# Kernel tuning notes

Hardware: AMD Instinct MI355X
Metric: run time of the kernel (lower is better)

## Reference

```python
"""Hybrid bidirectional encoder trunk (1 layer) applied to two request groups with shared weights.

Inputs:  x_prompt (BATCH, SEQ, D_MODEL), x_sample (DEC_BATCH, DEC_SEQ, D_MODEL), plus weights.
Outputs: (y_prompt (BATCH, SEQ, D_MODEL), y_sample (DEC_BATCH, DEC_SEQ, D_MODEL)).

Per layer: RMSNorm -> one combined input projection whose columns feed
  branch A: bidirectional S5 diagonal complex state-space layer (associative scan) + GLU to D_MODEL,
  branch B: bidirectional HGRN2 gated linear recurrence with state expansion (chunkwise) + per-head RMSNorm,
            swish output gate, projection to D_MODEL,
  per-channel sigmoid gates (from the same projection) merge the two branches, one output projection,
  residual add; RMSNorm -> PEER product-key single-neuron expert retrieval -> residual add.
Final RMSNorm. 16 learned meta tokens are prepended and dropped from the outputs.
"""
import math
import jax, jax.numpy as jnp
from jax import lax
import numpy as np

D_MODEL = 1024
BATCH = 1
SEQ = 16384
DEPTH = 1
DEC_BATCH = 2
DEC_SEQ = 16384

N_META = 16
EPS = 1e-6
S5_WIDTH = D_MODEL // 2
S5_GROUP = 16
S5_GROUPS = S5_WIDTH // S5_GROUP
S5_STATE = 64
S5_DT_MIN = 0.001
S5_DT_MAX = 0.1
HG_WIDTH = D_MODEL // 2
HG_HEAD_DIM = 128
HG_HEADS = HG_WIDTH // HG_HEAD_DIM
HG_CHUNK = 64
HG_PAD = HG_CHUNK - N_META
PEER_HEADS = 8
PEER_KEYS = 128
PEER_EXPERTS = PEER_KEYS * PEER_KEYS
PEER_QDIM = 256
PEER_HALF = PEER_QDIM // 2
PEER_TOPK = 16
PEER_BLOCK = 256
IN_SIZES = (S5_WIDTH, HG_WIDTH, HG_WIDTH, HG_WIDTH, HG_WIDTH, HG_WIDTH, D_MODEL, D_MODEL)
IN_COLS = S5_WIDTH + 5 * HG_WIDTH + 2 * D_MODEL


def rmsnorm(x, g):
    xf = x.astype(jnp.float32)
    y = xf * lax.rsqrt(jnp.mean(xf * xf, axis=-1, keepdims=True) + EPS) * g.astype(jnp.float32)
    return y.astype(x.dtype)


def _s5_combine(e1, e2):
    a1, b1 = e1
    a2, b2 = e2
    return a1 * a2, a2 * b1 + b2


def s5_mixer(u, lam_re, lam_im, log_step, b_re, b_im, c_re, c_im, d_skip):
    bsz, t, _ = u.shape
    f32 = jnp.float32
    uf = u.astype(f32).reshape(bsz, t, S5_GROUPS, S5_GROUP)
    bu = lax.complex(jnp.einsum('gnc,btgc->btgn', b_re.astype(f32), uf),
                     jnp.einsum('gnc,btgc->btgn', b_im.astype(f32), uf))
    state = None
    for direction in (0, 1):
        lam = lax.complex(lam_re[direction].astype(f32), lam_im[direction].astype(f32))
        step = jnp.exp(log_step[direction].astype(f32))[:, None]
        lam_bar = jnp.exp(lam * step)
        x_in = bu * ((lam_bar - 1.0) / lam)
        a = jnp.broadcast_to(lam_bar, x_in.shape)
        _, xs = lax.associative_scan(_s5_combine, (a, x_in), axis=1, reverse=(direction == 1))
        state = xs if state is None else state + xs
    c_mat = lax.complex(c_re.astype(f32), c_im.astype(f32))
    y = jnp.real(jnp.einsum('gcn,btgn->btgc', c_mat, state)).reshape(bsz, t, S5_WIDTH)
    y = y + d_skip.astype(f32) * u.astype(f32)
    return y.astype(u.dtype)


def hgrn2_chunked(q, log_f, k, v):
    bsz, t, h, dk = q.shape
    dv = v.shape[-1]
    n = t // HG_CHUNK

    def to_chunks(z):
        return z.reshape(bsz, n, HG_CHUNK, h, z.shape[-1]).transpose(1, 0, 3, 2, 4)

    qc, gc, kc, vc = to_chunks(q), to_chunks(log_f), to_chunks(k), to_chunks(v)
    b = jnp.cumsum(gc, axis=3)
    b_last = b[:, :, :, -1:, :]
    q_dec = qc * jnp.exp(b)
    k_inv = kc * jnp.exp(-b)
    k_end = kc * jnp.exp(b_last - b)
    mask = jnp.tril(jnp.ones((HG_CHUNK, HG_CHUNK), dtype=bool))
    scores = jnp.where(mask, jnp.einsum('nbhtd,nbhsd->nbhts', q_dec, k_inv), 0.0)
    o_intra = jnp.einsum('nbhts,nbhsv->nbhtv', scores, vc)
    chunk_kv = jnp.einsum('nbhsd,nbhsv->nbhdv', k_end, vc)
    decay = jnp.exp(b_last[:, :, :, 0, :])

    def step(s_prev, xs):
        q_d, dec, kv = xs
        o = jnp.einsum('bhtd,bhdv->bhtv', q_d, s_prev)
        return dec[..., None] * s_prev + kv, o

    s0 = jnp.zeros((bsz, h, dk, dv), jnp.float32)
    _, o_inter = lax.scan(step, s0, (q_dec, decay, chunk_kv))
    o = o_intra + o_inter
    return o.transpose(1, 0, 3, 2, 4).reshape(bsz, t, h, dv)


def hgrn2_mixer(q_pre, f_fwd, f_bwd, i_in, lb, norm_g):
    bsz, t, _ = q_pre.shape

    def heads(z):
        return z.astype(jnp.float32).reshape(bsz, t, HG_HEADS, HG_HEAD_DIM)

    def pad(z):
        return jnp.pad(z, ((0, 0), (HG_PAD, 0), (0, 0), (0, 0)))

    def flip(z):
        return jnp.flip(z, axis=1)

    q = pad(jax.nn.silu(heads(q_pre)))
    v = pad(heads(i_in))
    lbh = lb.astype(jnp.float32).reshape(HG_HEADS, HG_HEAD_DIM)
    o = None
    for direction, f_pre in enumerate((f_fwd, f_bwd)):
        g = lbh + (1.0 - lbh) * jax.nn.sigmoid(heads(f_pre))
        log_f = pad(jnp.log(g))
        k = pad(1.0 - g)
        if direction == 0:
            od = hgrn2_chunked(q, log_f, k, v)
        else:
            od = flip(hgrn2_chunked(flip(q), flip(log_f), flip(k), flip(v)))
        o = od if o is None else o + od
    o = o[:, HG_PAD:]
    o = o * lax.rsqrt(jnp.mean(o * o, axis=-1, keepdims=True) + EPS)
    return o.reshape(bsz, t, HG_WIDTH) * norm_g.astype(jnp.float32)


def peer(h, w_q, keys, u_tab, v_tab):
    bsz, t, d = h.shape
    flat = h.reshape(-1, d)
    n = flat.shape[0]
    nblk = -(-n // PEER_BLOCK)
    flat = jnp.pad(flat, ((0, nblk * PEER_BLOCK - n), (0, 0))).reshape(nblk, PEER_BLOCK, d)

    def block(hb):
        q = (hb @ w_q).reshape(PEER_BLOCK, PEER_HEADS, 2, PEER_HALF)
        s = jnp.einsum('nhpd,hpkd->nhpk', q, keys).astype(jnp.float32)
        s_top, i_top = lax.top_k(s, PEER_TOPK)
        cand = s_top[:, :, 0, :, None] + s_top[:, :, 1, None, :]
        c_top, c_idx = lax.top_k(cand.reshape(PEER_BLOCK, PEER_HEADS, PEER_TOPK * PEER_TOPK), PEER_TOPK)
        i1 = jnp.take_along_axis(i_top[:, :, 0], c_idx // PEER_TOPK, axis=-1)
        i2 = jnp.take_along_axis(i_top[:, :, 1], c_idx % PEER_TOPK, axis=-1)
        expert = i1 * PEER_KEYS + i2
        gate = jax.nn.softmax(c_top, axis=-1)
        act = jax.nn.gelu(jnp.einsum('nd,nhkd->nhk', hb, u_tab[expert]).astype(jnp.float32), approximate=False)
        return jnp.einsum('nhk,nhkd->nd', (gate * act).astype(hb.dtype), v_tab[expert])

    out = lax.map(block, flat).reshape(-1, d)[:n]
    return out.reshape(bsz, t, d)


def encoder(x, meta, norm1_g, w_in, s5_lam_re, s5_lam_im, s5_log_step, s5_b_re, s5_b_im,
            s5_c_re, s5_c_im, s5_d, w_glu, hg_lb, hg_norm_g, w_hg_out, w_out, norm2_g,
            peer_wq, peer_keys, peer_u, peer_v, final_g):
    bsz = x.shape[0]
    meta_b = jnp.broadcast_to(meta.astype(x.dtype)[None], (bsz, N_META, D_MODEL))
    hs = jnp.concatenate([meta_b, x], axis=1)
    lbs = jnp.cumsum(jax.nn.softmax(hg_lb.astype(jnp.float32), axis=0), axis=0)
    split_at = [int(c) for c in np.cumsum(IN_SIZES)[:-1]]
    for l in range(DEPTH):
        h = rmsnorm(hs, norm1_g[l])
        z = h @ w_in[l]
        u_s5, q_pre, f_fwd, f_bwd, i_in, o_gate, gate_a, gate_b = jnp.split(z, split_at, axis=-1)
        y_s5 = s5_mixer(u_s5, s5_lam_re[l], s5_lam_im[l], s5_log_step[l], s5_b_re[l], s5_b_im[l],
                        s5_c_re[l], s5_c_im[l], s5_d[l])
        ga, gb = jnp.split(jax.nn.gelu(y_s5, approximate=False) @ w_glu[l], 2, axis=-1)
        y_a = ga * jax.nn.sigmoid(gb)
        y_hg = hgrn2_mixer(q_pre, f_fwd, f_bwd, i_in, lbs[l], hg_norm_g[l]) * jax.nn.silu(o_gate.astype(jnp.float32))
        y_b = y_hg.astype(hs.dtype) @ w_hg_out[l]
        mixed = jax.nn.sigmoid(gate_a) * y_a + jax.nn.sigmoid(gate_b) * y_b
        hs = hs + mixed @ w_out[l]
        hs = hs + peer(rmsnorm(hs, norm2_g[l]), peer_wq[l], peer_keys[l], peer_u[l], peer_v[l])
    return rmsnorm(hs, final_g)[:, N_META:]


def setup_inputs(seed: int = 0) -> dict:
    key = jax.random.key(seed)
    ks = jax.random.split(key, 26)
    f32 = jnp.float32

    def nrm(k, shape, s):
        return jax.random.normal(k, shape, f32) * s

    lam_shape = (DEPTH, 2, S5_GROUPS, S5_STATE)
    n_idx = jnp.arange(S5_STATE, dtype=f32)
    log_lo, log_hi = math.log(S5_DT_MIN), math.log(S5_DT_MAX)
    return {
        "x_prompt": nrm(ks[0], (BATCH, SEQ, D_MODEL), 1.0),
        "x_sample": nrm(ks[1], (DEC_BATCH, DEC_SEQ, D_MODEL), 1.0),
        "meta": nrm(ks[2], (N_META, D_MODEL), 1.0),
        "norm1_g": 1.0 + nrm(ks[3], (DEPTH, D_MODEL), 0.01),
        "w_in": nrm(ks[4], (DEPTH, D_MODEL, IN_COLS), D_MODEL ** -0.5),
        "s5_lam_re": -0.5 + nrm(ks[5], lam_shape, 0.01),
        "s5_lam_im": math.pi * n_idx + nrm(ks[6], lam_shape, 0.01),
        "s5_log_step": log_lo + jax.random.uniform(ks[7], (DEPTH, 2, S5_GROUPS), f32) * (log_hi - log_lo),
        "s5_b_re": nrm(ks[8], (DEPTH, S5_GROUPS, S5_STATE, S5_GROUP), (2 * S5_GROUP) ** -0.5),
        "s5_b_im": nrm(ks[9], (DEPTH, S5_GROUPS, S5_STATE, S5_GROUP), (2 * S5_GROUP) ** -0.5),
        "s5_c_re": nrm(ks[10], (DEPTH, S5_GROUPS, S5_GROUP, S5_STATE), S5_STATE ** -0.5),
        "s5_c_im": nrm(ks[11], (DEPTH, S5_GROUPS, S5_GROUP, S5_STATE), S5_STATE ** -0.5),
        "s5_d": nrm(ks[12], (DEPTH, S5_WIDTH), 1.0),
        "w_glu": nrm(ks[13], (DEPTH, S5_WIDTH, 2 * D_MODEL), S5_WIDTH ** -0.5),
        "hg_lb": nrm(ks[14], (DEPTH + 1, HG_WIDTH), 0.1),
        "hg_norm_g": 1.0 + nrm(ks[15], (DEPTH, HG_WIDTH), 0.01),
        "w_hg_out": nrm(ks[16], (DEPTH, HG_WIDTH, D_MODEL), HG_WIDTH ** -0.5),
        "w_out": nrm(ks[17], (DEPTH, D_MODEL, D_MODEL), D_MODEL ** -0.5),
        "norm2_g": 1.0 + nrm(ks[18], (DEPTH, D_MODEL), 0.01),
        "peer_wq": nrm(ks[19], (DEPTH, D_MODEL, PEER_HEADS * PEER_QDIM), D_MODEL ** -0.5),
        "peer_keys": nrm(ks[20], (DEPTH, PEER_HEADS, 2, PEER_KEYS, PEER_HALF), PEER_HALF ** -0.5),
        "peer_u": nrm(ks[21], (DEPTH, PEER_EXPERTS, D_MODEL), D_MODEL ** -0.5),
        "peer_v": nrm(ks[22], (DEPTH, PEER_EXPERTS, D_MODEL), 0.2),
        "final_g": 1.0 + nrm(ks[23], (D_MODEL,), 0.01),
    }


def reference(x_prompt, x_sample, meta, norm1_g, w_in, s5_lam_re, s5_lam_im, s5_log_step, s5_b_re,
              s5_b_im, s5_c_re, s5_c_im, s5_d, w_glu, hg_lb, hg_norm_g, w_hg_out, w_out, norm2_g,
              peer_wq, peer_keys, peer_u, peer_v, final_g):
    y_prompt = encoder(x_prompt, meta, norm1_g, w_in, s5_lam_re, s5_lam_im, s5_log_step, s5_b_re,
                       s5_b_im, s5_c_re, s5_c_im, s5_d, w_glu, hg_lb, hg_norm_g, w_hg_out, w_out,
                       norm2_g, peer_wq, peer_keys, peer_u, peer_v, final_g)
    y_sample = encoder(x_sample, meta, norm1_g, w_in, s5_lam_re, s5_lam_im, s5_log_step, s5_b_re,
                       s5_b_im, s5_c_re, s5_c_im, s5_d, w_glu, hg_lb, hg_norm_g, w_hg_out, w_out,
                       norm2_g, peer_wq, peer_keys, peer_u, peer_v, final_g)
    return (y_prompt, y_sample)
```

## Files before the change

### kernel.hip

```cpp
#include <hip/hip_runtime.h>
#include <hip/hip_cooperative_groups.h>
#include <cstdio>
#include <cstdint>
#include <cmath>
namespace cg = cooperative_groups;

typedef unsigned short u16;
typedef __attribute__((ext_vector_type(8))) short bf16x8;
typedef __attribute__((ext_vector_type(16))) float f32x16;

#define MFMA32(a, b, c) __builtin_amdgcn_mfma_f32_32x32x16_bf16((a), (b), (c), 0, 0, 0)
#define ROWMAP(r, lane) (((r) & 3) + 8 * ((r) >> 2) + 4 * ((lane) >> 5))

constexpr int TP = 16448;
constexpr int NP = 3 * TP;
constexpr int NCH = 257;
constexpr int NCHT = 771;
constexpr int NR = 49152;
constexpr int ZLD = 2560;
constexpr int NTHR = 512;
constexpr int VSM = 64512;
constexpr int SMEM_BYTES = 256 * 264 * 2;

constexpr size_t OFF_WIN = 0;
// ... 26 lines not shown
  float* out;
  char* ws;
};


__device__ __forceinline__ int tid_() { int v = threadIdx.x; asm volatile("" : "+v"(v)); return v; }
__device__ __forceinline__ int bid_() { int v = blockIdx.x; asm volatile("" : "+s"(v)); return v; }
#define IDX_DECL const int tidx_ = tid_(); const int bidx_ = bid_(); (void)tidx_; (void)bidx_;
typedef __attribute__((ext_vector_type(2))) __bf16 bf16v2_t;
typedef __attribute__((ext_vector_type(2))) float f32v2_t;
__device__ __forceinline__ u16 f2bf(float f) { return __builtin_bit_cast(u16, (__bf16)f); }
__device__ __forceinline__ float bf2f(u16 h) { return __uint_as_float(((unsigned)h) << 16); }
__device__ __forceinline__ unsigned pack2(float a, float b) { f32v2_t v = {a, b}; return __builtin_bit_cast(unsigned, __builtin_convertvector(v, bf16v2_t)); }
__device__ __forceinline__ float lo2f(unsigned u) { return __uint_as_float(u << 16); }
__device__ __forceinline__ float hi2f(unsigned u) { return __uint_as_float(u & 0xFFFF0000u); }
__device__ __forceinline__ float sigm(float x) { return 1.f / (1.f + __expf(-x)); }
__device__ __forceinline__ float silu(float x) { return x / (1.f + __expf(-x)); }
__device__ __forceinline__ float gelu(float x) { return 0.5f * x * (1.f + erff(x * 0.70710678118654752f)); }
__device__ __forceinline__ const float* xrow(const Params& p, int r) {
  return (r < 16384) ? (p.in[0] + (size_t)r * 1024) : (p.in[1] + (size_t)(r - 16384) * 1024);
}
__device__ __forceinline__ float wsum(float v) {
  v += __shfl_xor(v, 1); v += __shfl_xor(v, 2); v += __shfl_xor(v, 4);
  v += __shfl_xor(v, 8); v += __shfl_xor(v, 16); v += __shfl_xor(v, 32);
  return v;
}
__device__ __forceinline__ void ins16(float (&a)[16], float v) {
#pragma unroll
  for (int j = 0; j < 16; j++) { float hi = fmaxf(a[j], v); v = fminf(a[j], v); a[j] = hi; }
}
__device__ __forceinline__ uint4 zero4() { return make_uint4(0u, 0u, 0u, 0u); }

// ... 9 lines not shown
  mt = r * MH + (q % MH); nt = q / MH;
  return r * MH < MT;
}

template <class LA, class LB>
__device__ __forceinline__ void gemm_main(f32x16 (&acc)[2][2], const int K, LA la, LB lb, char* smem, const int tid) {
  u16* sA = (u16*)smem;
  u16* sB = sA + 128 * 72;
  const int lane = tid & 63, w = tid >> 6, wm = w >> 1, wn = w & 1;
#pragma unroll
  for (int i = 0; i < 2; i++)
#pragma unroll
    for (int j = 0; j < 2; j++)
#pragma unroll
      for (int r = 0; r < 16; r++) acc[i][j][r] = 0.f;
  uint4 ra0[4], rb0[4], ra1[4], rb1[4];
#pragma unroll
  for (int i = 0; i < 4; i++) {
    const int id = tid + 256 * i;
    ra0[i] = la(id >> 3, (id & 7) * 8);
    rb0[i] = lb(id >> 3, (id & 7) * 8);
  }
#pragma unroll
  for (int i = 0; i < 4; i++) {
    const int id = tid + 256 * i;
    ra1[i] = la(id >> 3, 64 + (id & 7) * 8);
    rb1[i] = lb(id >> 3, 64 + (id & 7) * 8);
  }
#define GEMM_COMPUTE()                                                                       \
  _Pragma("unroll") for (int kk = 0; kk < 4; kk++) {                                         \
    const int ko = kk * 16 + 8 * (lane >> 5);                                                \
    const bf16x8 a0 = *(const bf16x8*)&sA[(64 * wm + (lane & 31)) * 72 + ko];                \
    const bf16x8 a1 = *(const bf16x8*)&sA[(64 * wm + 32 + (lane & 31)) * 72 + ko];           \
    const bf16x8 b0 = *(const bf16x8*)&sB[(64 * wn + (lane & 31)) * 72 + ko];                \
    const bf16x8 b1 = *(const bf16x8*)&sB[(64 * wn + 32 + (lane & 31)) * 72 + ko];           \
    acc[0][0] = MFMA32(a0, b0, acc[0][0]);                                                   \
    acc[0][1] = MFMA32(a0, b1, acc[0][1]);                                                   \
    acc[1][0] = MFMA32(a1, b0, acc[1][0]);                                                   \
    acc[1][1] = MFMA32(a1, b1, acc[1][1]);                                                   \
  }
  for (int k0 = 0; k0 < K; k0 += 128) {
    __syncthreads();
#pragma unroll
    for (int i = 0; i < 4; i++) {
      const int id = tid + 256 * i;
      const int r = id >> 3, kc = (id & 7) * 8;
      *(uint4*)&sA[r * 72 + kc] = ra0[i];
      *(uint4*)&sB[r * 72 + kc] = rb0[i];
    }
    __syncthreads();
    if (k0 + 128 < K) {
#pragma unroll
      for (int i = 0; i < 4; i++) {
        const int id = tid + 256 * i;
        ra0[i] = la(id >> 3, k0 + 128 + (id & 7) * 8);
        rb0[i] = lb(id >> 3, k0 + 128 + (id & 7) * 8);
      }
    }
    GEMM_COMPUTE()
    __syncthreads();
#pragma unroll
    for (int i = 0; i < 4; i++) {
      const int id = tid + 256 * i;
      const int r = id >> 3, kc = (id & 7) * 8;
      *(uint4*)&sA[r * 72 + kc] = ra1[i];
      *(uint4*)&sB[r * 72 + kc] = rb1[i];
    }
    __syncthreads();
    if (k0 + 192 < K) {
#pragma unroll
      for (int i = 0; i < 4; i++) {
        const int id = tid + 256 * i;
        ra1[i] = la(id >> 3, k0 + 192 + (id & 7) * 8);
        rb1[i] = lb(id >> 3, k0 + 192 + (id & 7) * 8);
      }
    }
    GEMM_COMPUTE()
  }
#undef GEMM_COMPUTE
}


template <class LA, class LB>
__device__ __forceinline__ void gemm512(f32x16 (&acc)[2][4], const int K, LA la, LB lb, char* smem, const int tid) {
  u16* sA = (u16*)smem;
  u16* sB = sA + 256 * 72;
  const int lane = tid & 63, w = tid >> 6, wm = w >> 1, wn = w & 1;
#pragma unroll
  for (int i = 0; i < 2; i++)
#pragma unroll
    for (int j = 0; j < 4; j++)
#pragma unroll
      for (int r = 0; r < 16; r++) acc[i][j][r] = 0.f;
  uint4 ra[4], rb[4];
#pragma unroll
  for (int i = 0; i < 4; i++) {
    const int id = tid + 512 * i;
    ra[i] = la(id >> 3, (id & 7) * 8);
    rb[i] = lb(id >> 3, (id & 7) * 8);
  }
  for (int k0 = 0; k0 < K; k0 += 64) {
    __syncthreads();
#pragma unroll
    for (int i = 0; i < 4; i++) {
      const int id = tid + 512 * i;
      const int r = id >> 3, kc = (id & 7) * 8;
      *(uint4*)&sA[r * 72 + kc] = ra[i];
      *(uint4*)&sB[r * 72 + kc] = rb[i];
    }
    __syncthreads();
    if (k0 + 64 < K) {
#pragma unroll
      for (int i = 0; i < 4; i++) {
        const int id = tid + 512 * i;
        ra[i] = la(id >> 3, k0 + 64 + (id & 7) * 8);
        rb[i] = lb(id >> 3, k0 + 64 + (id & 7) * 8);
      }
    }
#pragma unroll
    for (int kk = 0; kk < 4; kk++) {
      const int ko = kk * 16 + 8 * (lane >> 5);
      const bf16x8 a0 = *(const bf16x8*)&sA[(64 * wm + (lane & 31)) * 72 + ko];
      const bf16x8 a1 = *(const bf16x8*)&sA[(64 * wm + 32 + (lane & 31)) * 72 + ko];
#pragma unroll
      for (int j = 0; j < 4; j++) {
        const bf16x8 b = *(const bf16x8*)&sB[(128 * wn + 32 * j + (lane & 31)) * 72 + ko];
        acc[0][j] = MFMA32(a0, b, acc[0][j]);
        acc[1][j] = MFMA32(a1, b, acc[1][j]);
      }
    }
  }
}
#define STAGE512(Ct, OPEXPR)                                                                \
  _Pragma("unroll") for (int i = 0; i < 2; i++)                                             \
  _Pragma("unroll") for (int j = 0; j < 4; j++)                                             \
  _Pragma("unroll") for (int r = 0; r < 16; r++) {                                          \
    const float v_ = acc[i][j][r];                                                          \
    (Ct)[(64 * ewm + 32 * i + ROWMAP(r, elane)) * 264 + 128 * ewn + 32 * j + (elane & 31)] = f2bf(OPEXPR); \
  }
#define EPI_DECL                                                                            \
  int te = tid; asm volatile("" : "+v"(te));                                                \
  const int elane = te & 63, ewm = te >> 7, ewn = (te >> 6) & 1; (void)elane; (void)ewm; (void)ewn;
__device__ __forceinline__ int prow(int r) { return r + 64 * ((r >> 14) + 1); }

#define STAGE_TILE(Ct, OPEXPR)                                                              \
  __syncthreads();                                                                          \
  _Pragma("unroll") for (int i = 0; i < 2; i++)                                             \
  _Pragma("unroll") for (int j = 0; j < 2; j++)                                             \
  _Pragma("unroll") for (int r = 0; r < 16; r++) {                                          \
    const float v_ = acc[i][j][r];                                                          \
    (Ct)[(64 * wm + 32 * i + ROWMAP(r, lane)) * 136 + 64 * wn + 32 * j + (lane & 31)] = f2bf(OPEXPR); \
  }                                                                                         \
  __syncthreads();

__device__ __forceinline__ uint4 mul8(const uint4 a, const uint4 b) {
  uint4 o;
  o.x = pack2(lo2f(a.x) * lo2f(b.x), hi2f(a.x) * hi2f(b.x));
// ... 5 lines not shown
__device__ __forceinline__ uint4 fma8v(const uint4 a, const uint4 b, const uint4 c) {
  uint4 o;
  o.x = pack2(lo2f(a.x) + lo2f(b.x) * lo2f(c.x), hi2f(a.x) + hi2f(b.x) * hi2f(c.x));
  o.y = pack2(lo2f(a.y) + lo2f(b.y) * lo2f(c.y), hi2f(a.y) + hi2f(b.y) * hi2f(c.y));
  o.z = pack2(lo2f(a.z) + lo2f(b.z) * lo2f(c.z), hi2f(a.z) + hi2f(b.z) * hi2f(c.z));
  o.w = pack2(lo2f(a.w) + lo2f(b.w) * lo2f(c.w), hi2f(a.w) + hi2f(b.w) * hi2f(c.w));
  return o;
}

__device__ __forceinline__ void tconv(const float* __restrict__ src, u16* __restrict__ dst, int K, int N, bool perm) {
  IDX_DECL
  const int items = N * (K >> 3);
  for (int it = bidx_ * NTHR + tidx_; it < items; it += gridDim.x * NTHR) {
    const int np = it % N, k8 = it / N;
    int n = np;
    if (perm) { const int G = np >> 6, wi = np & 63; n = (wi >> 5) * 1024 + G * 32 + (wi & 31); }
    const float* s = src + (size_t)(k8 * 8) * N + n;
    uint4 o;
    o.x = pack2(s[0], s[(size_t)N]);
    o.y = pack2(s[2 * (size_t)N], s[3 * (size_t)N]);
    o.z = pack2(s[4 * (size_t)N], s[5 * (size_t)N]);
    o.w = pack2(s[6 * (size_t)N], s[7 * (size_t)N]);
    *(uint4*)(dst + (size_t)np * K + k8 * 8) = o;
  }
}
__device__ __forceinline__ void pconv(const float* __restrict__ src, u16* __restrict__ dst, size_t n) {
  IDX_DECL
  const size_t items = n >> 3;
  for (size_t it = (size_t)bidx_ * NTHR + tidx_; it < items; it += (size_t)gridDim.x * NTHR) {
    const float4 a = ((const float4*)src)[2 * it], b = ((const float4*)src)[2 * it + 1];
    uint4 o;
// ... 163 lines not shown
__device__ __forceinline__ void ph_g1(const Params& p, int pass, char* smem) {
  IDX_DECL
  const u16* H = (const u16*)(p.ws + OFF_H);
  const u16* W = (const u16*)(p.ws + OFF_WIN) + (size_t)pass * 2560 * 1024;
  u16* Z = (u16*)(p.ws + OFF_ZA);
  u16* YHG = (u16*)(p.ws + OFF_YHG);
  const float* lbp = p.in[14];
  const int tid = tidx_;
  const int MT = pass ? (NR / 256) : ((NP + 255) / 256);
  u16* Ct = (u16*)smem;
  for (int tile = bidx_; tile < MT * 10; tile += gridDim.x) {
    const int ch = tile / (MT * 5), rem = tile - ch * (MT * 5);
    const int mt = rem / 5, nt = ch * 5 + (rem - mt * 5);
    const int n0 = nt * 256;
    const int m0 = pass ? prow(mt * 256) : mt * 256;
    f32x16 acc[2][4];
    auto la = [&](int r, int k) -> uint4 { return *(const uint4*)(H + (size_t)(m0 + r) * 1024 + k); };
    auto lb = [&](int r, int k) -> uint4 { return *(const uint4*)(W + (size_t)(n0 + r) * 1024 + k); };
    gemm512(acc, 1024, la, lb, smem, tid);
    EPI_DECL
    const int nh = n0 + 128 * ewn;
    __syncthreads();
    if (pass == 0) {
      if (nh >= 512 && nh < 1024) {
        STAGE512(Ct, silu(v_))
      } else if (nh >= 1024 && nh < 2048) {
        float lbv[4];
#pragma unroll
        for (int jj = 0; jj < 4; jj++) {
          const int c = (nh + 32 * jj + (elane & 31)) & 511;
          lbv[jj] = 1.f - sigm(lbp[c] - lbp[512 + c]);
        }
        STAGE512(Ct, lbv[j] / (1.f + __expf(v_)))
      } else {
        STAGE512(Ct, v_)
      }
      __syncthreads();
#pragma unroll 4
      for (int q = 0; q < 16; q++) {
        const int id = te + 512 * q, row = id >> 5, c8 = (id & 31) * 8;
        const int gm = m0 + row;
        if (gm < NP) *(uint4*)(Z + (size_t)gm * ZLD + n0 + c8) = *(const uint4*)&Ct[row * 264 + c8];
      }
    } else {
      if (nh < 512) {
        STAGE512(Ct, silu(v_))
      } else {
        STAGE512(Ct, sigm(v_))
      }
      __syncthreads();
      if (n0 < 512) {
#pragma unroll 4
        for (int q = 0; q < 16; q++) {
          const int id = te + 512 * q, row = id >> 5, c8 = (id & 31) * 8;
          uint4* dst = (uint4*)(YHG + (size_t)(m0 + row) * 512 + n0 + c8);
          *dst = mul8(*dst, *(const uint4*)&Ct[row * 264 + c8]);
        }
      } else {
#pragma unroll 4
        for (int q = 0; q < 16; q++) {
          const int id = te + 512 * q, row = id >> 5, c8 = (id & 31) * 8;
          *(uint4*)(Z + (size_t)(m0 + row) * 2048 + (n0 - 512) + c8) = *(const uint4*)&Ct[row * 264 + c8];
        }
      }
    }
  }
}

__device__ __forceinline__ void ph_s5_mpart(const Params& p) {
  IDX_DECL
  const float* KT = (const float*)((char*)p.out + O2_KTAB);
  u16* MC = (u16*)((char*)p.out + O2_MCAT);
  const float* dsk = p.in[12];
  for (int it = bidx_ * NTHR + tidx_; it < 32 * 1024 * 128; it += gridDim.x * NTHR) {
    const int k8 = it & 127, nrow = (it >> 7) & 1023, g = it >> 17;
    const int t = nrow >> 4, c = nrow & 15, s = k8 >> 1, c0 = (k8 & 1) * 8;
    float v[8];
#pragma unroll
    for (int q = 0; q < 8; q++) {
      const int c2 = c0 + q;
// ... 5 lines not shown
    }
    uint4 o; o.x = pack2(v[0], v[1]); o.y = pack2(v[2], v[3]); o.z = pack2(v[4], v[5]); o.w = pack2(v[6], v[7]);
    *(uint4*)(MC + ((size_t)(g * 1024 + nrow)) * 1280 + k8 * 8) = o;
  }
}

__device__ __forceinline__ void ph_s5_egemm(const Params& p, char* smem) {
  IDX_DECL
  const u16* ZA = (const u16*)(p.ws + OFF_ZA);
  const u16* QM = (const u16*)((char*)p.out + O2_QM);
  float* E = (float*)((char*)p.out + O2_E);
  const int tid = tidx_;
  for (int tile = bidx_; tile < 32 * 4; tile += gridDim.x) {
    const int g = tile >> 2, mt = tile & 3;
    const int m0 = mt * 256;
    f32x16 acc[2][4];
    auto la = [&](int r, int k) -> uint4 {
      const int m = m0 + r;
      return (m < NCHT) ? *(const uint4*)(ZA + ((size_t)m * 64 + (k >> 4)) * ZLD + g * 16 + (k & 15)) : zero4();
    };
    auto lb = [&](int r, int k) -> uint4 { return *(const uint4*)(QM + ((size_t)(g * 256 + r)) * 1024 + k); };
    gemm512(acc, 1024, la, lb, smem, tid);
    EPI_DECL
#pragma unroll
    for (int i = 0; i < 2; i++)
#pragma unroll
      for (int j = 0; j < 4; j++)
#pragma unroll
        for (int r = 0; r < 16; r++) {
          const int m = m0 + 64 * ewm + 32 * i + ROWMAP(r, elane);
          const int n = 128 * ewn + 32 * j + (elane & 31);
          if (m < NCHT) E[((size_t)(g * NCHT + m)) * 256 + n] = acc[i][j][r];
        }
  }
}

__device__ __forceinline__ void ph_s5_carry(const Params& p) {
  IDX_DECL
  const float2* PW = (const float2*)((char*)p.out + O2_PW);
  const float* E = (const float*)((char*)p.out + O2_E);
  u16* CY = (u16*)((char*)p.out + O2_CARRY);
  for (int it = bidx_ * NTHR + tidx_; it < 3 * 32 * 2 * 64; it += gridDim.x * NTHR) {
    const int n = it & 63, dir = (it >> 6) & 1, g = (it >> 7) & 31, seq = it >> 12;
    const float2 a = PW[((g * 2 + dir) * 65 + 64) * 64 + n];
    const size_t base = ((size_t)(g * NCHT + seq * NCH)) * 256 + dir * 128 + n;
    float cr = 0.f, ci = 0.f;
    for (int c0 = 0; c0 < 256; c0 += 16) {
// ... 15 lines not shown
    CY[base + (size_t)c * 256] = f2bf(cr); CY[base + (size_t)c * 256 + 64] = f2bf(ci);
  }
}

__device__ __forceinline__ void ph_s5_final(const Params& p, char* smem) {
  IDX_DECL
  const u16* ZA = (const u16*)(p.ws + OFF_ZA);
  const u16* MC = (const u16*)((char*)p.out + O2_MCAT);
  const u16* CY = (const u16*)((char*)p.out + O2_CARRY);
  u16* YS = (u16*)((char*)p.out + O2_YS5);
  const int tid = tidx_;
  u16* Ct = (u16*)smem;
  for (int tile = bidx_; tile < 32 * 3 * 4; tile += gridDim.x) {
    const int nt = tile & 3, seq = (tile >> 2) % 3, g = tile / 12;
    const int mbase = seq * NCH + 1, n0 = nt * 256;
    f32x16 acc[2][4];
    auto la = [&](int r, int k) -> uint4 {
      const int m = mbase + r;
      if (k < 1024) return *(const uint4*)(ZA + ((size_t)m * 64 + (k >> 4)) * ZLD + g * 16 + (k & 15));
      return *(const uint4*)(CY + ((size_t)(g * NCHT + m)) * 256 + (k - 1024));
    };
    auto lb = [&](int r, int k) -> uint4 { return *(const uint4*)(MC + ((size_t)(g * 1024 + n0 + r)) * 1280 + k); };
    gemm512(acc, 1280, la, lb, smem, tid);
    EPI_DECL
    __syncthreads();
    STAGE512(Ct, gelu(v_))
    __syncthreads();
#pragma unroll 4
    for (int q = 0; q < 16; q++) {
      const int id = te + 512 * q, row = id >> 5, c8 = (id & 31) * 8;
      const int m = mbase + row, n = n0 + c8;
      *(uint4*)(YS + ((size_t)m * 64 + (n >> 4)) * 512 + g * 16 + (n & 15)) = *(const uint4*)&Ct[row * 264 + c8];
    }
  }
}

__device__ __forceinline__ void ph_h1(const Params& p, int seq, char* smem0) {
  IDX_DECL
  char* smem = smem0 + (tidx_ >> 8) * VSM;
  u16* VT = (u16*)smem;
// ... 239 lines not shown
      }
  }
}

__device__ __forceinline__ void ph_g2(const Params& p, char* smem) {
  IDX_DECL
  const u16* A = (const u16*)((char*)p.out + O2_YS5);
  const u16* W = (const u16*)(p.ws + OFF_WGLU);
  const u16* ZB = (const u16*)(p.ws + OFF_ZA);
  u16* MIX = (u16*)(p.ws + OFF_H);
  const int tid = tidx_;
  u16* Ct = (u16*)smem;
  for (int tile = bidx_; tile < (NR / 256) * 8; tile += gridDim.x) {
    const int mt = tile >> 3, nt = tile & 7;
    const int m0 = prow(mt * 256), n0 = nt * 256;
    f32x16 acc[2][4];
    auto la = [&](int r, int k) -> uint4 { return *(const uint4*)(A + (size_t)(m0 + r) * 512 + k); };
    auto lb = [&](int r, int k) -> uint4 { return *(const uint4*)(W + (size_t)(n0 + r) * 512 + k); };
    gemm512(acc, 512, la, lb, smem, tid);
    EPI_DECL
    __syncthreads();
#pragma unroll
    for (int i = 0; i < 2; i++)
#pragma unroll
      for (int jj = 0; jj < 2; jj++)
#pragma unroll
        for (int r = 0; r < 16; r++)
          Ct[(64 * ewm + 32 * i + ROWMAP(r, elane)) * 136 + (2 * ewn + jj) * 32 + (elane & 31)] =
              f2bf(acc[i][2 * jj][r] * sigm(acc[i][2 * jj + 1][r]));
    __syncthreads();
    const int cb = n0 >> 1;
#pragma unroll 4
    for (int q = 0; q < 8; q++) {
      const int id = te + 512 * q, row = id >> 4, c8 = (id & 15) * 8;
      const size_t gm = (size_t)(m0 + row);
      *(uint4*)(MIX + gm * 1024 + cb + c8) = mul8(*(const uint4*)(ZB + gm * 2048 + cb + c8), *(const uint4*)&Ct[row * 136 + c8]);
    }
  }
}

__device__ __forceinline__ void ph_g3(const Params& p, char* smem) {
  IDX_DECL
  const u16* A = (const u16*)(p.ws + OFF_YHG);
  const u16* W = (const u16*)(p.ws + OFF_WHG);
  const u16* ZB = (const u16*)(p.ws + OFF_ZA);
  u16* MIX = (u16*)(p.ws + OFF_H);
  const int tid = tidx_;
  u16* Ct = (u16*)smem;
  for (int tile = bidx_; tile < (NR / 256) * 4; tile += gridDim.x) {
    const int mt = tile >> 2, nt = tile & 3;
    const int m0 = prow(mt * 256), n0 = nt * 256;
    f32x16 acc[2][4];
    auto la = [&](int r, int k) -> uint4 { return *(const uint4*)(A + (size_t)(m0 + r) * 512 + k); };
    auto lb = [&](int r, int k) -> uint4 { return *(const uint4*)(W + (size_t)(n0 + r) * 512 + k); };
    gemm512(acc, 512, la, lb, smem, tid);
    EPI_DECL
    __syncthreads();
    STAGE512(Ct, v_)
    __syncthreads();
#pragma unroll 4
    for (int q = 0; q < 16; q++) {
      const int id = te + 512 * q, row = id >> 5, c8 = (id & 31) * 8;
      const size_t gm = (size_t)(m0 + row);
      const int col = n0 + c8;
      uint4* dst = (uint4*)(MIX + gm * 1024 + col);
      *dst = fma8v(*dst, *(const uint4*)(ZB + gm * 2048 + 1024 + col), *(const uint4*)&Ct[row * 264 + c8]);
    }
  }
}

__device__ __forceinline__ void ph_g4(const Params& p, char* smem) {
  IDX_DECL
  const u16* A = (const u16*)(p.ws + OFF_H);
  const u16* W = (const u16*)(p.ws + OFF_WOUT);
  const int tid = tidx_;
  u16* Ct = (u16*)smem;
  for (int tile = bidx_; tile < (NR / 256) * 4; tile += gridDim.x) {
    const int mt = tile >> 2, nt = tile & 3;
    const int r0 = mt * 256, m0 = prow(r0), n0 = nt * 256;
    f32x16 acc[2][4];
    auto la = [&](int r, int k) -> uint4 { return *(const uint4*)(A + (size_t)(m0 + r) * 1024 + k); };
    auto lb = [&](int r, int k) -> uint4 { return *(const uint4*)(W + (size_t)(n0 + r) * 1024 + k); };
    gemm512(acc, 1024, la, lb, smem, tid);
    EPI_DECL
    __syncthreads();
    STAGE512(Ct, v_)
    __syncthreads();
    const float* xb = xrow(p, r0);
#pragma unroll 4
    for (int q = 0; q < 16; q++) {
      const int id = te + 512 * q, row = id >> 5, c8 = (id & 31) * 8;
      const uint4 c = *(const uint4*)&Ct[row * 264 + c8];
      const float4 xa = *(const float4*)(xb + (size_t)row * 1024 + n0 + c8);
      const float4 xc = *(const float4*)(xb + (size_t)row * 1024 + n0 + c8 + 4);
      float* o = p.out + (size_t)(r0 + row) * 1024 + n0 + c8;
      *(float4*)o = make_float4(xa.x + lo2f(c.x), xa.y + hi2f(c.x), xa.z + lo2f(c.y), xa.w + hi2f(c.y));
      *(float4*)(o + 4) = make_float4(xc.x + lo2f(c.z), xc.y + hi2f(c.z), xc.z + lo2f(c.w), xc.w + hi2f(c.w));
    }
  }
}
// ... 252 lines not shown
#pragma unroll
      for (int q = 0; q < 16; q++) ss += acc[q] * acc[q];
      ss = wsum(ss);
      const float rs = rsqrtf(ss * (1.f / 1024.f) + 1e-6f);
      ((float4*)orow)[4 * lane] = make_float4(acc[0] * rs * fg0.x, acc[1] * rs * fg0.y, acc[2] * rs * fg0.z, acc[3] * rs * fg0.w);
      ((float4*)orow)[4 * lane + 1] = make_float4(acc[4] * rs * fg1.x, acc[5] * rs * fg1.y, acc[6] * rs * fg1.z, acc[7] * rs * fg1.w);
      ((float4*)orow)[4 * lane + 2] = make_float4(acc[8] * rs * fg2.x, acc[9] * rs * fg2.y, acc[10] * rs * fg2.z, acc[11] * rs * fg2.w);
      ((float4*)orow)[4 * lane + 3] = make_float4(acc[12] * rs * fg3.x, acc[13] * rs * fg3.y, acc[14] * rs * fg3.z, acc[15] * rs * fg3.w);
    }
  }
}

__global__ void __launch_bounds__(512, 2) mega(Params p) {
  IDX_DECL
  cg::grid_group grid = cg::this_grid();
  extern __shared__ __attribute__((aligned(16))) char smem[];

  if (bidx_ == 0 && tidx_ < 64) ((unsigned*)(p.ws + OFF_CNT))[tidx_] = 0u;
  tconv(p.in[4], (u16*)(p.ws + OFF_WIN), 1024, 5120, false);
  tconv(p.in[13], (u16*)(p.ws + OFF_WGLU), 512, 2048, true);
  tconv(p.in[16], (u16*)(p.ws + OFF_WHG), 512, 1024, false);
  tconv(p.in[17], (u16*)(p.ws + OFF_WOUT), 1024, 1024, false);
  tconv(p.in[19], (u16*)(p.ws + OFF_WQ), 1024, 2048, false);
  pconv(p.in[20], (u16*)(p.ws + OFF_KEYS), 16ull * 128 * 128);
  ph_norm1(p);
  ph_s5_pw(p);
  grid.sync();
  ph_s5_tabs(p);
  ph_g1(p, 0, smem);
  grid.sync();
  ph_s5_mpart(p);
// ... 57 lines not shown
```

Measured before the change: 5.073 ms.

## Rewrite 256x256 GEMM with direct global-to-LDS loads, swizzled LDS, 16x16 MFMA

```diff
diff --git a/kernel.hip b/kernel.hip
--- a/kernel.hip
+++ b/kernel.hip
@@ -64,8 +64,8 @@
 __device__ __forceinline__ unsigned pack2(float a, float b) { f32v2_t v = {a, b}; return __builtin_bit_cast(unsigned, __builtin_convertvector(v, bf16v2_t)); }
 __device__ __forceinline__ float lo2f(unsigned u) { return __uint_as_float(u << 16); }
 __device__ __forceinline__ float hi2f(unsigned u) { return __uint_as_float(u & 0xFFFF0000u); }
-__device__ __forceinline__ float sigm(float x) { return 1.f / (1.f + __expf(-x)); }
-__device__ __forceinline__ float silu(float x) { return x / (1.f + __expf(-x)); }
+__device__ __forceinline__ float sigm(float x) { return __builtin_amdgcn_rcpf(1.f + __expf(-x)); }
+__device__ __forceinline__ float silu(float x) { return x * __builtin_amdgcn_rcpf(1.f + __expf(-x)); }
 __device__ __forceinline__ float gelu(float x) { return 0.5f * x * (1.f + erff(x * 0.70710678118654752f)); }
 __device__ __forceinline__ const float* xrow(const Params& p, int r) {
   return (r < 16384) ? (p.in[0] + (size_t)r * 1024) : (p.in[1] + (size_t)(r - 16384) * 1024);
@@ -105,105 +105,27 @@
     for (int j = 0; j < 2; j++)
 #pragma unroll
       for (int r = 0; r < 16; r++) acc[i][j][r] = 0.f;
-  uint4 ra0[4], rb0[4], ra1[4], rb1[4];
+  uint4 ra[4], rb[4];
 #pragma unroll
   for (int i = 0; i < 4; i++) {
     const int id = tid + 256 * i;
-    ra0[i] = la(id >> 3, (id & 7) * 8);
-    rb0[i] = lb(id >> 3, (id & 7) * 8);
-  }
-#pragma unroll
-  for (int i = 0; i < 4; i++) {
-    const int id = tid + 256 * i;
-    ra1[i] = la(id >> 3, 64 + (id & 7) * 8);
-    rb1[i] = lb(id >> 3, 64 + (id & 7) * 8);
-  }
-#define GEMM_COMPUTE()                                                                       \
-  _Pragma("unroll") for (int kk = 0; kk < 4; kk++) {                                         \
-    const int ko = kk * 16 + 8 * (lane >> 5);                                                \
-    const bf16x8 a0 = *(const bf16x8*)&sA[(64 * wm + (lane & 31)) * 72 + ko];                \
-    const bf16x8 a1 = *(const bf16x8*)&sA[(64 * wm + 32 + (lane & 31)) * 72 + ko];           \
-    const bf16x8 b0 = *(const bf16x8*)&sB[(64 * wn + (lane & 31)) * 72 + ko];                \
-    const bf16x8 b1 = *(const bf16x8*)&sB[(64 * wn + 32 + (lane & 31)) * 72 + ko];           \
-    acc[0][0] = MFMA32(a0, b0, acc[0][0]);                                                   \
-    acc[0][1] = MFMA32(a0, b1, acc[0][1]);                                                   \
-    acc[1][0] = MFMA32(a1, b0, acc[1][0]);                                                   \
-    acc[1][1] = MFMA32(a1, b1, acc[1][1]);                                                   \
-  }
-  for (int k0 = 0; k0 < K; k0 += 128) {
+    ra[i] = la(id >> 3, (id & 7) * 8);
+    rb[i] = lb(id >> 3, (id & 7) * 8);
+  }
+  for (int k0 = 0; k0 < K; k0 += 64) {
     __syncthreads();
 #pragma unroll
     for (int i = 0; i < 4; i++) {
       const int id = tid + 256 * i;
       const int r = id >> 3, kc = (id & 7) * 8;
-      *(uint4*)&sA[r * 72 + kc] = ra0[i];
-      *(uint4*)&sB[r * 72 + kc] = rb0[i];
-    }
-    __syncthreads();
-    if (k0 + 128 < K) {
+      *(uint4*)&sA[r * 72 + kc] = ra[i];
+      *(uint4*)&sB[r * 72 + kc] = rb[i];
+    }
+    __syncthreads();
+    if (k0 + 64 < K) {
 #pragma unroll
       for (int i = 0; i < 4; i++) {
         const int id = tid + 256 * i;
-        ra0[i] = la(id >> 3, k0 + 128 + (id & 7) * 8);
-        rb0[i] = lb(id >> 3, k0 + 128 + (id & 7) * 8);
-      }
-    }
-    GEMM_COMPUTE()
-    __syncthreads();
-#pragma unroll
-    for (int i = 0; i < 4; i++) {
-      const int id = tid + 256 * i;
-      const int r = id >> 3, kc = (id & 7) * 8;
-      *(uint4*)&sA[r * 72 + kc] = ra1[i];
-      *(uint4*)&sB[r * 72 + kc] = rb1[i];
-    }
-    __syncthreads();
-    if (k0 + 192 < K) {
-#pragma unroll
-      for (int i = 0; i < 4; i++) {
-        const int id = tid + 256 * i;
-        ra1[i] = la(id >> 3, k0 + 192 + (id & 7) * 8);
-        rb1[i] = lb(id >> 3, k0 + 192 + (id & 7) * 8);
-      }
-    }
-    GEMM_COMPUTE()
-  }
-#undef GEMM_COMPUTE
-}
-
-
-template <class LA, class LB>
-__device__ __forceinline__ void gemm512(f32x16 (&acc)[2][4], const int K, LA la, LB lb, char* smem, const int tid) {
-  u16* sA = (u16*)smem;
-  u16* sB = sA + 256 * 72;
-  const int lane = tid & 63, w = tid >> 6, wm = w >> 1, wn = w & 1;
-#pragma unroll
-  for (int i = 0; i < 2; i++)
-#pragma unroll
-    for (int j = 0; j < 4; j++)
-#pragma unroll
-      for (int r = 0; r < 16; r++) acc[i][j][r] = 0.f;
-  uint4 ra[4], rb[4];
-#pragma unroll
-  for (int i = 0; i < 4; i++) {
-    const int id = tid + 512 * i;
-    ra[i] = la(id >> 3, (id & 7) * 8);
-    rb[i] = lb(id >> 3, (id & 7) * 8);
-  }
-  for (int k0 = 0; k0 < K; k0 += 64) {
-    __syncthreads();
-#pragma unroll
-    for (int i = 0; i < 4; i++) {
-      const int id = tid + 512 * i;
-      const int r = id >> 3, kc = (id & 7) * 8;
-      *(uint4*)&sA[r * 72 + kc] = ra[i];
-      *(uint4*)&sB[r * 72 + kc] = rb[i];
-    }
-    __syncthreads();
-    if (k0 + 64 < K) {
-#pragma unroll
-      for (int i = 0; i < 4; i++) {
-        const int id = tid + 512 * i;
         ra[i] = la(id >> 3, k0 + 64 + (id & 7) * 8);
         rb[i] = lb(id >> 3, k0 + 64 + (id & 7) * 8);
       }
@@ -213,25 +135,87 @@
       const int ko = kk * 16 + 8 * (lane >> 5);
       const bf16x8 a0 = *(const bf16x8*)&sA[(64 * wm + (lane & 31)) * 72 + ko];
       const bf16x8 a1 = *(const bf16x8*)&sA[(64 * wm + 32 + (lane & 31)) * 72 + ko];
-#pragma unroll
-      for (int j = 0; j < 4; j++) {
-        const bf16x8 b = *(const bf16x8*)&sB[(128 * wn + 32 * j + (lane & 31)) * 72 + ko];
-        acc[0][j] = MFMA32(a0, b, acc[0][j]);
-        acc[1][j] = MFMA32(a1, b, acc[1][j]);
-      }
-    }
-  }
+      const bf16x8 b0 = *(const bf16x8*)&sB[(64 * wn + (lane & 31)) * 72 + ko];
+      const bf16x8 b1 = *(const bf16x8*)&sB[(64 * wn + 32 + (lane & 31)) * 72 + ko];
+      acc[0][0] = MFMA32(a0, b0, acc[0][0]);
+      acc[0][1] = MFMA32(a0, b1, acc[0][1]);
+      acc[1][0] = MFMA32(a1, b0, acc[1][0]);
+      acc[1][1] = MFMA32(a1, b1, acc[1][1]);
+    }
+  }
+}
+
+
+typedef __attribute__((ext_vector_type(4))) float f32x4;
+__device__ __forceinline__ int lds_byte(int r, int c) {
+  const int st = (r >> 4) * 2 + (c >> 5), ob = (r & 15) * 64 + (c & 31) * 2;
+  return st * 1024 + (ob ^ (((ob >> 9) & 1) << 5));
+}
+__device__ __forceinline__ void stage_rc(int b, int& R, int& C) {
+  const int st = b >> 10, sb = b & 1023, swz = sb ^ (((sb >> 9) & 1) << 5);
+  R = (st >> 1) * 16 + (swz >> 6);
+  C = (st & 1) * 32 + ((swz & 63) >> 1);
+}
+#define WAIT_V0() asm volatile("s_waitcnt vmcnt(0)" ::: "memory")
+template <class PA, class PB>
+__device__ __forceinline__ void gemm512(f32x4 (&acc)[8][4], const int K, PA pa, PB pb, char* smem, const int tid) {
+  constexpr int TILE_B = 256 * 64 * 2, STAGE_B = 2 * TILE_B;
+  const int wid = tid >> 6, lane = tid & 63, wr = wid >> 2, wc = wid & 3, fr = lane & 15, fq = lane >> 4;
+  int sR[4], sC[4];
+#pragma unroll
+  for (int i = 0; i < 4; i++) stage_rc(wid * 1024 + i * 8192 + lane * 16, sR[i], sC[i]);
+#pragma unroll
+  for (int m = 0; m < 8; m++)
+#pragma unroll
+    for (int n = 0; n < 4; n++) { acc[m][n][0] = 0.f; acc[m][n][1] = 0.f; acc[m][n][2] = 0.f; acc[m][n][3] = 0.f; }
+#define GLDS_STAGE(buf, kt)                                                                                   \
+  _Pragma("unroll") for (int i = 0; i < 4; i++) {                                                             \
+    __builtin_amdgcn_global_load_lds((const unsigned*)pa(sR[i], (kt) * 64 + sC[i]),                           \
+                                     (unsigned*)(smem + (buf) * STAGE_B + wid * 1024 + i * 8192), 16, 0, 0);  \
+    __builtin_amdgcn_global_load_lds((const unsigned*)pb(sR[i], (kt) * 64 + sC[i]),                           \
+                                     (unsigned*)(smem + (buf) * STAGE_B + TILE_B + wid * 1024 + i * 8192), 16, 0, 0); \
+  }
+  __syncthreads();
+  GLDS_STAGE(0, 0)
+  WAIT_V0();
+  __syncthreads();
+  const int nt = K >> 6;
+  for (int t = 0; t < nt; t++) {
+    const int cur = t & 1;
+    if (t + 1 < nt) { GLDS_STAGE(cur ^ 1, t + 1) }
+    const char* sa = smem + cur * STAGE_B;
+    const char* sb = sa + TILE_B;
+#pragma unroll
+    for (int ks = 0; ks < 2; ks++) {
+      bf16x8 At[8], Bf[4];
+#pragma unroll
+      for (int m = 0; m < 8; m++) At[m] = *(const bf16x8*)(sa + lds_byte(wr * 128 + m * 16 + fr, ks * 32 + fq * 8));
+#pragma unroll
+      for (int n = 0; n < 4; n++) Bf[n] = *(const bf16x8*)(sb + lds_byte(wc * 64 + n * 16 + fr, ks * 32 + fq * 8));
+#pragma unroll
+      for (int m = 0; m < 8; m++)
+#pragma unroll
+        for (int n = 0; n < 4; n++) acc[m][n] = __builtin_amdgcn_mfma_f32_16x16x32_bf16(At[m], Bf[n], acc[m][n], 0, 0, 0);
+      __builtin_amdgcn_sched_barrier(0);
+    }
+    WAIT_V0();
+    __syncthreads();
+  }
+#undef GLDS_STAGE
 }
 #define STAGE512(Ct, OPEXPR)                                                                \
-  _Pragma("unroll") for (int i = 0; i < 2; i++)                                             \
-  _Pragma("unroll") for (int j = 0; j < 4; j++)                                             \
-  _Pragma("unroll") for (int r = 0; r < 16; r++) {                                          \
-    const float v_ = acc[i][j][r];                                                          \
-    (Ct)[(64 * ewm + 32 * i + ROWMAP(r, elane)) * 264 + 128 * ewn + 32 * j + (elane & 31)] = f2bf(OPEXPR); \
+  _Pragma("unroll") for (int m = 0; m < 8; m++) {                                           \
+    _Pragma("unroll") for (int n = 0; n < 4; n++)                                           \
+    _Pragma("unroll") for (int j = 0; j < 4; j++) {                                         \
+      const float v_ = acc[m][n][j];                                                        \
+      (Ct)[(128 * ewr + 16 * m + 4 * efq + j) * 264 + 64 * ewc + 16 * n + efr] = f2bf(OPEXPR); \
+    }                                                                                       \
+    __builtin_amdgcn_sched_barrier(0);                                                      \
   }
 #define EPI_DECL                                                                            \
   int te = tid; asm volatile("" : "+v"(te));                                                \
-  const int elane = te & 63, ewm = te >> 7, ewn = (te >> 6) & 1; (void)elane; (void)ewm; (void)ewn;
+  const int ewr = te >> 8, ewc = (te >> 6) & 3, efr = te & 15, efq = (te >> 4) & 3;         \
+  (void)ewr; (void)ewc; (void)efr; (void)efq;
 __device__ __forceinline__ int prow(int r) { return r + 64 * ((r >> 14) + 1); }
 
 #define STAGE_TILE(Ct, OPEXPR)                                                              \
@@ -267,7 +251,7 @@
   for (int it = bidx_ * NTHR + tidx_; it < items; it += gridDim.x * NTHR) {
     const int np = it % N, k8 = it / N;
     int n = np;
-    if (perm) { const int G = np >> 6, wi = np & 63; n = (wi >> 5) * 1024 + G * 32 + (wi & 31); }
+    if (perm) { const int G = np >> 5, wi = np & 31; n = (wi >> 4) * 1024 + G * 16 + (wi & 15); }
     const float* s = src + (size_t)(k8 * 8) * N + n;
     uint4 o;
     o.x = pack2(s[0], s[(size_t)N]);
@@ -461,56 +445,58 @@
     const int mt = rem / 5, nt = ch * 5 + (rem - mt * 5);
     const int n0 = nt * 256;
     const int m0 = pass ? prow(mt * 256) : mt * 256;
-    f32x16 acc[2][4];
-    auto la = [&](int r, int k) -> uint4 { return *(const uint4*)(H + (size_t)(m0 + r) * 1024 + k); };
-    auto lb = [&](int r, int k) -> uint4 { return *(const uint4*)(W + (size_t)(n0 + r) * 1024 + k); };
-    gemm512(acc, 1024, la, lb, smem, tid);
+    f32x4 acc[8][4];
+    const u16* Ab = H + (size_t)m0 * 1024;
+    const u16* Bb = W + (size_t)n0 * 1024;
+    auto pa = [&](int r, int k) -> const u16* { return Ab + (r * 1024 + k); };
+    auto pb = [&](int r, int k) -> const u16* { return Bb + (r * 1024 + k); };
+    gemm512(acc, 1024, pa, pb, smem, tid);
     EPI_DECL
-    const int nh = n0 + 128 * ewn;
-    __syncthreads();
+    STAGE512(Ct, v_)
+    __syncthreads();
+#define MAP8(z, F) make_uint4(pack2(F(lo2f(z.x)), F(hi2f(z.x))), pack2(F(lo2f(z.y)), F(hi2f(z.y))), \
+                              pack2(F(lo2f(z.z)), F(hi2f(z.z))), pack2(F(lo2f(z.w)), F(hi2f(z.w))))
     if (pass == 0) {
-      if (nh >= 512 && nh < 1024) {
-        STAGE512(Ct, silu(v_))
-      } else if (nh >= 1024 && nh < 2048) {
-        float lbv[4];
-#pragma unroll
-        for (int jj = 0; jj < 4; jj++) {
-          const int c = (nh + 32 * jj + (elane & 31)) & 511;
-          lbv[jj] = 1.f - sigm(lbp[c] - lbp[512 + c]);
-        }
-        STAGE512(Ct, lbv[j] / (1.f + __expf(v_)))
-      } else {
-        STAGE512(Ct, v_)
-      }
-      __syncthreads();
-#pragma unroll 4
+      const int typ = (n0 >= 512 && n0 < 1024) ? 1 : ((n0 >= 1024 && n0 < 2048) ? 2 : 0);
+#pragma unroll 2
       for (int q = 0; q < 16; q++) {
         const int id = te + 512 * q, row = id >> 5, c8 = (id & 31) * 8;
         const int gm = m0 + row;
-        if (gm < NP) *(uint4*)(Z + (size_t)gm * ZLD + n0 + c8) = *(const uint4*)&Ct[row * 264 + c8];
+        uint4 z = *(const uint4*)&Ct[row * 264 + c8];
+        if (typ == 1) {
+          z = MAP8(z, silu);
+        } else if (typ == 2) {
+          const int c = (n0 + c8) & 511;
+          const float4 a0 = *(const float4*)(lbp + c), a1 = *(const float4*)(lbp + c + 4);
+          const float4 b0 = *(const float4*)(lbp + 512 + c), b1 = *(const float4*)(lbp + 512 + c + 4);
+          z.x = pack2((1.f - sigm(a0.x - b0.x)) * sigm(-lo2f(z.x)), (1.f - sigm(a0.y - b0.y)) * sigm(-hi2f(z.x)));
+          z.y = pack2((1.f - sigm(a0.z - b0.z)) * sigm(-lo2f(z.y)), (1.f - sigm(a0.w - b0.w)) * sigm(-hi2f(z.y)));
+          z.z = pack2((1.f - sigm(a1.x - b1.x)) * sigm(-lo2f(z.z)), (1.f - sigm(a1.y - b1.y)) * sigm(-hi2f(z.z)));
+          z.w = pack2((1.f - sigm(a1.z - b1.z)) * sigm(-lo2f(z.w)), (1.f - sigm(a1.w - b1.w)) * sigm(-hi2f(z.w)));
+        }
+        if (gm < NP) *(uint4*)(Z + (size_t)gm * ZLD + n0 + c8) = z;
       }
     } else {
-      if (nh < 512) {
-        STAGE512(Ct, silu(v_))
-      } else {
-        STAGE512(Ct, sigm(v_))
-      }
-      __syncthreads();
       if (n0 < 512) {
-#pragma unroll 4
+#pragma unroll 2
         for (int q = 0; q < 16; q++) {
           const int id = te + 512 * q, row = id >> 5, c8 = (id & 31) * 8;
+          uint4 z = *(const uint4*)&Ct[row * 264 + c8];
+          z = MAP8(z, silu);
           uint4* dst = (uint4*)(YHG + (size_t)(m0 + row) * 512 + n0 + c8);
-          *dst = mul8(*dst, *(const uint4*)&Ct[row * 264 + c8]);
+          *dst = mul8(*dst, z);
         }
       } else {
-#pragma unroll 4
+#pragma unroll 2
         for (int q = 0; q < 16; q++) {
           const int id = te + 512 * q, row = id >> 5, c8 = (id & 31) * 8;
-          *(uint4*)(Z + (size_t)(m0 + row) * 2048 + (n0 - 512) + c8) = *(const uint4*)&Ct[row * 264 + c8];
+          uint4 z = *(const uint4*)&Ct[row * 264 + c8];
+          z = MAP8(z, sigm);
+          *(uint4*)(Z + (size_t)(m0 + row) * 2048 + (n0 - 512) + c8) = z;
         }
       }
     }
+#undef MAP8
   }
 }
 
@@ -546,23 +532,22 @@
   for (int tile = bidx_; tile < 32 * 4; tile += gridDim.x) {
     const int g = tile >> 2, mt = tile & 3;
     const int m0 = mt * 256;
-    f32x16 acc[2][4];
-    auto la = [&](int r, int k) -> uint4 {
-      const int m = m0 + r;
-      return (m < NCHT) ? *(const uint4*)(ZA + ((size_t)m * 64 + (k >> 4)) * ZLD + g * 16 + (k & 15)) : zero4();
-    };
-    auto lb = [&](int r, int k) -> uint4 { return *(const uint4*)(QM + ((size_t)(g * 256 + r)) * 1024 + k); };
-    gemm512(acc, 1024, la, lb, smem, tid);
+    f32x4 acc[8][4];
+    const u16* Ab = ZA + (size_t)m0 * 64 * ZLD + g * 16;
+    const u16* Bb = QM + (size_t)g * 256 * 1024;
+    auto pa = [&](int r, int k) -> const u16* { return Ab + ((size_t)(r * 64 + (k >> 4)) * ZLD + (k & 15)); };
+    auto pb = [&](int r, int k) -> const u16* { return Bb + (r * 1024 + k); };
+    gemm512(acc, 1024, pa, pb, smem, tid);
     EPI_DECL
 #pragma unroll
-    for (int i = 0; i < 2; i++)
-#pragma unroll
-      for (int j = 0; j < 4; j++)
-#pragma unroll
-        for (int r = 0; r < 16; r++) {
-          const int m = m0 + 64 * ewm + 32 * i + ROWMAP(r, elane);
-          const int n = 128 * ewn + 32 * j + (elane & 31);
-          if (m < NCHT) E[((size_t)(g * NCHT + m)) * 256 + n] = acc[i][j][r];
+    for (int m = 0; m < 8; m++)
+#pragma unroll
+      for (int n = 0; n < 4; n++)
+#pragma unroll
+        for (int j = 0; j < 4; j++) {
+          const int mm = m0 + 128 * ewr + 16 * m + 4 * efq + j;
+          const int nn = 64 * ewc + 16 * n + efr;
+          if (mm < NCHT) E[((size_t)(g * NCHT + mm)) * 256 + nn] = acc[m][n][j];
         }
   }
 }
@@ -608,16 +593,16 @@
   for (int tile = bidx_; tile < 32 * 3 * 4; tile += gridDim.x) {
     const int nt = tile & 3, seq = (tile >> 2) % 3, g = tile / 12;
     const int mbase = seq * NCH + 1, n0 = nt * 256;
-    f32x16 acc[2][4];
-    auto la = [&](int r, int k) -> uint4 {
-      const int m = mbase + r;
-      if (k < 1024) return *(const uint4*)(ZA + ((size_t)m * 64 + (k >> 4)) * ZLD + g * 16 + (k & 15));
-      return *(const uint4*)(CY + ((size_t)(g * NCHT + m)) * 256 + (k - 1024));
+    f32x4 acc[8][4];
+    const u16* Au = ZA + (size_t)mbase * 64 * ZLD + g * 16;
+    const u16* Ac = CY + ((size_t)(g * NCHT + mbase)) * 256;
+    const u16* Bb = MC + ((size_t)(g * 1024 + n0)) * 1280;
+    auto pa = [&](int r, int k) -> const u16* {
+      return (k < 1024) ? (Au + ((size_t)(r * 64 + (k >> 4)) * ZLD + (k & 15))) : (Ac + (r * 256 + (k - 1024)));
     };
-    auto lb = [&](int r, int k) -> uint4 { return *(const uint4*)(MC + ((size_t)(g * 1024 + n0 + r)) * 1280 + k); };
-    gemm512(acc, 1280, la, lb, smem, tid);
+    auto pb = [&](int r, int k) -> const u16* { return Bb + (r * 1280 + k); };
+    gemm512(acc, 1280, pa, pb, smem, tid);
     EPI_DECL
-    __syncthreads();
     STAGE512(Ct, gelu(v_))
     __syncthreads();
 #pragma unroll 4
@@ -887,27 +872,29 @@
   for (int tile = bidx_; tile < (NR / 256) * 8; tile += gridDim.x) {
     const int mt = tile >> 3, nt = tile & 7;
     const int m0 = prow(mt * 256), n0 = nt * 256;
-    f32x16 acc[2][4];
-    auto la = [&](int r, int k) -> uint4 { return *(const uint4*)(A + (size_t)(m0 + r) * 512 + k); };
-    auto lb = [&](int r, int k) -> uint4 { return *(const uint4*)(W + (size_t)(n0 + r) * 512 + k); };
-    gemm512(acc, 512, la, lb, smem, tid);
+    f32x4 acc[8][4];
+    const u16* Ab = A + (size_t)m0 * 512;
+    const u16* Bb = W + (size_t)n0 * 512;
+    auto pa = [&](int r, int k) -> const u16* { return Ab + (r * 512 + k); };
+    auto pb = [&](int r, int k) -> const u16* { return Bb + (r * 512 + k); };
+    gemm512(acc, 512, pa, pb, smem, tid);
     EPI_DECL
-    __syncthreads();
-#pragma unroll
-    for (int i = 0; i < 2; i++)
-#pragma unroll
-      for (int jj = 0; jj < 2; jj++)
-#pragma unroll
-        for (int r = 0; r < 16; r++)
-          Ct[(64 * ewm + 32 * i + ROWMAP(r, elane)) * 136 + (2 * ewn + jj) * 32 + (elane & 31)] =
-              f2bf(acc[i][2 * jj][r] * sigm(acc[i][2 * jj + 1][r]));
+    STAGE512(Ct, v_)
     __syncthreads();
     const int cb = n0 >> 1;
-#pragma unroll 4
+#pragma unroll 2
     for (int q = 0; q < 8; q++) {
-      const int id = te + 512 * q, row = id >> 4, c8 = (id & 15) * 8;
+      const int id = te + 512 * q, row = id >> 4, oc = (id & 15) * 8;
       const size_t gm = (size_t)(m0 + row);
-      *(uint4*)(MIX + gm * 1024 + cb + c8) = mul8(*(const uint4*)(ZB + gm * 2048 + cb + c8), *(const uint4*)&Ct[row * 136 + c8]);
+      const u16* cp = &Ct[row * 264 + (oc >> 4) * 32 + (oc & 15)];
+      const uint4 ga = *(const uint4*)cp, gb = *(const uint4*)(cp + 16);
+      const uint4 sg = *(const uint4*)(ZB + gm * 2048 + cb + oc);
+      uint4 o;
+      o.x = pack2(lo2f(sg.x) * lo2f(ga.x) * sigm(lo2f(gb.x)), hi2f(sg.x) * hi2f(ga.x) * sigm(hi2f(gb.x)));
+      o.y = pack2(lo2f(sg.y) * lo2f(ga.y) * sigm(lo2f(gb.y)), hi2f(sg.y) * hi2f(ga.y) * sigm(hi2f(gb.y)));
+      o.z = pack2(lo2f(sg.z) * lo2f(ga.z) * sigm(lo2f(gb.z)), hi2f(sg.z) * hi2f(ga.z) * sigm(hi2f(gb.z)));
+      o.w = pack2(lo2f(sg.w) * lo2f(ga.w) * sigm(lo2f(gb.w)), hi2f(sg.w) * hi2f(ga.w) * sigm(hi2f(gb.w)));
+      *(uint4*)(MIX + gm * 1024 + cb + oc) = o;
     }
   }
 }
@@ -923,15 +910,16 @@
   for (int tile = bidx_; tile < (NR / 256) * 4; tile += gridDim.x) {
     const int mt = tile >> 2, nt = tile & 3;
     const int m0 = prow(mt * 256), n0 = nt * 256;
-    f32x16 acc[2][4];
-    auto la = [&](int r, int k) -> uint4 { return *(const uint4*)(A + (size_t)(m0 + r) * 512 + k); };
-    auto lb = [&](int r, int k) -> uint4 { return *(const uint4*)(W + (size_t)(n0 + r) * 512 + k); };
-    gemm512(acc, 512, la, lb, smem, tid);
+    f32x4 acc[8][4];
+    const u16* Ab = A + (size_t)m0 * 512;
+    const u16* Bb = W + (size_t)n0 * 512;
+    auto pa = [&](int r, int k) -> const u16* { return Ab + (r * 512 + k); };
+    auto pb = [&](int r, int k) -> const u16* { return Bb + (r * 512 + k); };
+    gemm512(acc, 512, pa, pb, smem, tid);
     EPI_DECL
-    __syncthreads();
     STAGE512(Ct, v_)
     __syncthreads();
-#pragma unroll 4
+#pragma unroll 2
     for (int q = 0; q < 16; q++) {
       const int id = te + 512 * q, row = id >> 5, c8 = (id & 31) * 8;
       const size_t gm = (size_t)(m0 + row);
@@ -951,12 +939,13 @@
   for (int tile = bidx_; tile < (NR / 256) * 4; tile += gridDim.x) {
     const int mt = tile >> 2, nt = tile & 3;
     const int r0 = mt * 256, m0 = prow(r0), n0 = nt * 256;
-    f32x16 acc[2][4];
-    auto la = [&](int r, int k) -> uint4 { return *(const uint4*)(A + (size_t)(m0 + r) * 1024 + k); };
-    auto lb = [&](int r, int k) -> uint4 { return *(const uint4*)(W + (size_t)(n0 + r) * 1024 + k); };
-    gemm512(acc, 1024, la, lb, smem, tid);
+    f32x4 acc[8][4];
+    const u16* Ab = A + (size_t)m0 * 1024;
+    const u16* Bb = W + (size_t)n0 * 1024;
+    auto pa = [&](int r, int k) -> const u16* { return Ab + (r * 1024 + k); };
+    auto pb = [&](int r, int k) -> const u16* { return Bb + (r * 1024 + k); };
+    gemm512(acc, 1024, pa, pb, smem, tid);
     EPI_DECL
-    __syncthreads();
     STAGE512(Ct, v_)
     __syncthreads();
     const float* xb = xrow(p, r0);
@@ -1239,7 +1228,7 @@
 __global__ void __launch_bounds__(512, 2) mega(Params p) {
   IDX_DECL
   cg::grid_group grid = cg::this_grid();
-  extern __shared__ __attribute__((aligned(16))) char smem[];
+  extern __shared__ __attribute__((aligned(1024))) char smem[];
 
   if (bidx_ == 0 && tidx_ < 64) ((unsigned*)(p.ws + OFF_CNT))[tidx_] = 0u;
   tconv(p.in[4], (u16*)(p.ws + OFF_WIN), 1024, 5120, false);
```

Result: faster. 4.871 ms (-4.0%).
